# Kernel optimization log

Measured on AMD Instinct MI355X. Metric: run time of the kernel, lower is better.

## Reference

```python
import math
import jax, jax.numpy as jnp
from jax import lax
import numpy as np

D_MODEL = 1024
BATCH = 8
SEQ = 2048
DEPTH = 4
DEC_BATCH = 128
DEC_SEQ = 4
PAST_LEN = 16384

DN_HEADS = 4
DN_DK = 128
DN_DV = 128
DN_KEY_WIDTH = DN_HEADS * DN_DK
DN_VAL_WIDTH = DN_HEADS * DN_DV
DN_QKV = 2 * DN_KEY_WIDTH + DN_VAL_WIDTH
DN_CONV = 4
DN_CHUNK = 64
LRU_WIDTH = D_MODEL // 2
LRU_BLOCKS = 4
LRU_BW = LRU_WIDTH // LRU_BLOCKS
LRU_CONV = 4
LRU_C = 8.0
D_FF = 3 * D_MODEL
FFN_CONV = 3
NORM_EPS = 1e-6
SPLIT_SIZES = (DN_QKV, DN_VAL_WIDTH, DN_HEADS, DN_HEADS, LRU_WIDTH, LRU_WIDTH, D_MODEL, D_MODEL)
IN_COLS = sum(SPLIT_SIZES)
SPLIT_POINTS = [int(v) for v in np.cumsum(SPLIT_SIZES)[:-1]]


def rmsnorm(x, w):
    xf = x.astype(jnp.float32)
    y = xf * lax.rsqrt(jnp.mean(xf * xf, axis=-1, keepdims=True) + NORM_EPS)
    return (y * w.astype(jnp.float32)).astype(x.dtype)


def l2norm(x):
    return x * lax.rsqrt(jnp.sum(x * x, axis=-1, keepdims=True) + NORM_EPS)


def causal_dwconv(x, buf, w):
    width = w.shape[0]
    seq = x.shape[1]
    xp = jnp.concatenate([buf.astype(x.dtype), x], axis=1)
    y = xp[:, 0:seq] * w[0]
    for j in range(1, width):
        y = y + xp[:, j:j + seq] * w[j]
    return y, xp[:, xp.shape[1] - (width - 1):]


def gated_delta_rule(q, k, v, g, beta, s0):
    bsz, seq, nh, dk = q.shape
    dv = v.shape[-1]
    c = min(DN_CHUNK, seq)
    n = -(-seq // c)
    pad = n * c - seq

    def blocks(t):
        t = jnp.pad(t, [(0, 0), (0, pad)] + [(0, 0)] * (t.ndim - 2))
        t = t.reshape((bsz, n, c) + t.shape[2:])
        return jnp.swapaxes(t, 2, 3)

    q, k, v, g, beta = (blocks(t) for t in (q * (dk ** -0.5), k, v, g, beta))
    gc = jnp.cumsum(g, axis=-1)
    idx = jnp.arange(c)
    incl = idx[:, None] >= idx[None, :]
    strict = idx[:, None] > idx[None, :]
    diff = gc[..., :, None] - gc[..., None, :]
    decay = jnp.where(incl, jnp.exp(jnp.where(incl, diff, 0.0)), 0.0)
    kb = k * beta[..., None]
    vb = v * beta[..., None]
    m = jnp.where(strict, jnp.einsum('bnhid,bnhjd->bnhij', kb, k) * decay, 0.0)
    eye = jnp.eye(c, dtype=m.dtype)
    rhs = jnp.concatenate([vb, kb * jnp.exp(gc)[..., None]], axis=-1)
    sol = lax.linalg.triangular_solve(m + eye, rhs, left_side=True, lower=True, unit_diagonal=True)
    u, w = sol[..., :dv], sol[..., dv:]
    attn = jnp.einsum('bnhid,bnhjd->bnhij', q, k) * decay
    qg = q * jnp.exp(gc)[..., None]
    kd = k * jnp.exp(gc[..., -1:] - gc)[..., None]
    glast = jnp.exp(gc[..., -1])

    def step(s, xs):
        u_i, w_i, qg_i, attn_i, kd_i, gl_i = xs
        v_new = u_i - jnp.einsum('bhck,bhkv->bhcv', w_i, s)
        o_i = jnp.einsum('bhck,bhkv->bhcv', qg_i, s) + jnp.einsum('bhij,bhjv->bhiv', attn_i, v_new)
        s = s * gl_i[..., None, None] + jnp.einsum('bhck,bhcv->bhkv', kd_i, v_new)
        return s, o_i

    xs = tuple(jnp.moveaxis(t, 1, 0) for t in (u, w, qg, attn, kd, glast))
    s_final, o = lax.scan(step, s0, xs)
    o = jnp.transpose(o, (1, 0, 3, 2, 4)).reshape(bsz, n * c, nh, dv)[:, :seq]
    return o, s_final


def _linear_combine(left, right):
    a_l, b_l = left
    a_r, b_r = right
    return a_l * a_r, a_r * b_l + b_r


def rg_lru(xb, h0, wa, ba, wx, bx, lam, start_pos):
    f32 = jnp.float32
    bsz, seq, width = xb.shape
    xf = xb.astype(f32)
    xblk = xf.reshape(bsz, seq, LRU_BLOCKS, LRU_BW)
    r = jax.nn.sigmoid(jnp.einsum('blnc,ncd->blnd', xblk, wa.astype(f32)).reshape(bsz, seq, width) + ba.astype(f32))
    i = jax.nn.sigmoid(jnp.einsum('blnc,ncd->blnd', xblk, wx.astype(f32)).reshape(bsz, seq, width) + bx.astype(f32))
    log_a = -LRU_C * r * jax.nn.softplus(-lam.astype(f32))
    a = jnp.exp(log_a)
    mult = jnp.sqrt(-jnp.expm1(2.0 * log_a))
    pos = start_pos + jnp.arange(seq)
    mult = jnp.where((pos == 0)[None, :, None], 1.0, mult)
    b = mult * i * xf
    b = jnp.concatenate([b[:, :1] + a[:, :1] * h0.astype(f32)[:, None], b[:, 1:]], axis=1)
    _, h = lax.associative_scan(_linear_combine, (a, b), axis=1)
    return h, h[:, -1]


def hybrid_layer(x, dn_buf, dn_s, lru_buf, lru_h, ffn_buf, lw, start_pos):
    (norm1_w, w_in, dn_conv_w, dn_A_log, dn_dt_bias, dn_norm_w, lru_conv_w, lru_conv_b,
     lru_wa, lru_ba, lru_wx, lru_bx, lru_lambda, w_branch_a, w_branch_b, w_o,
     norm2_w, ffn_w_in, ffn_conv_w, ffn_w_down) = lw
    f32 = jnp.float32
    bsz, seq, _ = x.shape
    h = rmsnorm(x, norm1_w)
    proj = jnp.einsum('bld,dc->blc', h, w_in)
    qkv, z, a_in, b_in, lru_x, lru_y, gate_a, gate_b = jnp.split(proj, SPLIT_POINTS, axis=-1)

    qkv, new_dn_buf = causal_dwconv(qkv, dn_buf, dn_conv_w)
    qkv = jax.nn.silu(qkv).astype(f32)
    q, k, v = jnp.split(qkv, [DN_KEY_WIDTH, 2 * DN_KEY_WIDTH], axis=-1)
    q = l2norm(q.reshape(bsz, seq, DN_HEADS, DN_DK))
    k = l2norm(k.reshape(bsz, seq, DN_HEADS, DN_DK))
    v = v.reshape(bsz, seq, DN_HEADS, DN_DV)
    beta = jax.nn.sigmoid(b_in.astype(f32))
    g = -jnp.exp(dn_A_log.astype(f32)) * jax.nn.softplus(a_in.astype(f32) + dn_dt_bias.astype(f32))
    o, new_s = gated_delta_rule(q, k, v, g, beta, dn_s.astype(f32))
    zf = z.astype(f32).reshape(bsz, seq, DN_HEADS, DN_DV)
    o = rmsnorm(o, dn_norm_w) * jax.nn.silu(zf)
    o_a = o.reshape(bsz, seq, DN_VAL_WIDTH).astype(x.dtype)

    xc, new_lru_buf = causal_dwconv(lru_x, lru_buf, lru_conv_w)
    xc = xc + lru_conv_b
    hseq, new_h = rg_lru(xc, lru_h, lru_wa, lru_ba, lru_wx, lru_bx, lru_lambda, start_pos)
    o_b = (hseq * jax.nn.gelu(lru_y.astype(f32), approximate=True)).astype(x.dtype)

    br_a = jnp.einsum('blc,cd->bld', o_a, w_branch_a)
    br_b = jnp.einsum('blc,cd->bld', o_b, w_branch_b)
    merged = jax.nn.sigmoid(gate_a) * br_a + jax.nn.sigmoid(gate_b) * br_b
    x = x + jnp.einsum('bld,de->ble', merged, w_o)

    h2 = rmsnorm(x, norm2_w)
    gu = jnp.einsum('bld,df->blf', h2, ffn_w_in)
    gate, up = jnp.split(gu, [D_FF], axis=-1)
    gate, new_ffn_buf = causal_dwconv(gate, ffn_buf, ffn_conv_w)
    x = x + jnp.einsum('blf,fd->bld', jax.nn.gelu(gate, approximate=True) * up, ffn_w_down)
    return (x, new_dn_buf, new_s.astype(dn_s.dtype), new_lru_buf, new_h.astype(lru_h.dtype), new_ffn_buf)


def run_trunk(x, dn_buf, dn_s, lru_buf, lru_h, ffn_buf, weights, final_norm_w, start_pos):
    outs = ([], [], [], [], [])
    for l in range(DEPTH):
        lw = tuple(w[l] for w in weights)
        x, *new = hybrid_layer(x, dn_buf[l], dn_s[l], lru_buf[l], lru_h[l], ffn_buf[l], lw, start_pos)
        for lst, s in zip(outs, new):
            lst.append(s)
    y = rmsnorm(x, final_norm_w)
    return (y, jnp.stack(outs[0]), jnp.stack(outs[1]), jnp.stack(outs[2]), jnp.stack(outs[3]), jnp.stack(outs[4]))


def setup_inputs(seed: int = 0) -> dict:
    key = jax.random.key(seed)
    ks = jax.random.split(key, 32)
    f32 = jnp.float32

    def nrm(k, shape, scale):
        return jax.random.normal(k, shape, f32) * scale

    dt = jnp.exp(jax.random.uniform(ks[11], (DEPTH, DN_HEADS), f32, math.log(1e-3), math.log(1e-1)))
    u = jax.random.uniform(ks[19], (DEPTH, LRU_WIDTH), f32, 0.9, 0.999)
    s = u ** (1.0 / LRU_C)
    return {
        'x_prompt': nrm(ks[0], (BATCH, SEQ, D_MODEL), 1.0),
        'x_sample': nrm(ks[1], (DEC_BATCH, DEC_SEQ, D_MODEL), 1.0),
        'state_dn_conv': nrm(ks[2], (DEPTH, DEC_BATCH, DN_CONV - 1, DN_QKV), 1.0),
        'state_dn': nrm(ks[3], (DEPTH, DEC_BATCH, DN_HEADS, DN_DK, DN_DV), 0.3),
        'state_lru_conv': nrm(ks[4], (DEPTH, DEC_BATCH, LRU_CONV - 1, LRU_WIDTH), 1.0),
        'state_lru': nrm(ks[5], (DEPTH, DEC_BATCH, LRU_WIDTH), 1.0),
        'state_ffn_conv': nrm(ks[6], (DEPTH, DEC_BATCH, FFN_CONV - 1, D_FF), 1.0),
        'norm1_w': 1.0 + nrm(ks[7], (DEPTH, D_MODEL), 0.02),
        'w_in': nrm(ks[8], (DEPTH, D_MODEL, IN_COLS), D_MODEL ** -0.5),
        'dn_conv_w': nrm(ks[9], (DEPTH, DN_CONV, DN_QKV), DN_CONV ** -0.5),
        'dn_A_log': jnp.log(jax.random.uniform(ks[10], (DEPTH, DN_HEADS), f32, 1.0, 16.0)),
        'dn_dt_bias': dt + jnp.log(-jnp.expm1(-dt)),
        'dn_norm_w': 1.0 + nrm(ks[12], (DEPTH, DN_DV), 0.02),
        'lru_conv_w': nrm(ks[13], (DEPTH, LRU_CONV, LRU_WIDTH), LRU_CONV ** -0.5),
        'lru_conv_b': nrm(ks[14], (DEPTH, LRU_WIDTH), 0.02),
        'lru_wa': nrm(ks[15], (DEPTH, LRU_BLOCKS, LRU_BW, LRU_BW), LRU_BW ** -0.5),
        'lru_ba': nrm(ks[16], (DEPTH, LRU_WIDTH), 0.02),
        'lru_wx': nrm(ks[17], (DEPTH, LRU_BLOCKS, LRU_BW, LRU_BW), LRU_BW ** -0.5),
        'lru_bx': nrm(ks[18], (DEPTH, LRU_WIDTH), 0.02),
        'lru_lambda': jnp.log(s) - jnp.log1p(-s),
        'w_branch_a': nrm(ks[20], (DEPTH, DN_VAL_WIDTH, D_MODEL), DN_VAL_WIDTH ** -0.5),
        'w_branch_b': nrm(ks[21], (DEPTH, LRU_WIDTH, D_MODEL), LRU_WIDTH ** -0.5),
        'w_o': nrm(ks[22], (DEPTH, D_MODEL, D_MODEL), D_MODEL ** -0.5),
        'norm2_w': 1.0 + nrm(ks[23], (DEPTH, D_MODEL), 0.02),
        'ffn_w_in': nrm(ks[24], (DEPTH, D_MODEL, 2 * D_FF), D_MODEL ** -0.5),
        'ffn_conv_w': nrm(ks[25], (DEPTH, FFN_CONV, D_FF), FFN_CONV ** -0.5),
        'ffn_w_down': nrm(ks[26], (DEPTH, D_FF, D_MODEL), D_FF ** -0.5),
        'final_norm_w': 1.0 + nrm(ks[27], (D_MODEL,), 0.02),
    }


def reference(x_prompt, x_sample, state_dn_conv, state_dn, state_lru_conv, state_lru, state_ffn_conv,
              norm1_w, w_in, dn_conv_w, dn_A_log, dn_dt_bias, dn_norm_w, lru_conv_w, lru_conv_b,
              lru_wa, lru_ba, lru_wx, lru_bx, lru_lambda, w_branch_a, w_branch_b, w_o,
              norm2_w, ffn_w_in, ffn_conv_w, ffn_w_down, final_norm_w):
    weights = (norm1_w, w_in, dn_conv_w, dn_A_log, dn_dt_bias, dn_norm_w, lru_conv_w, lru_conv_b,
               lru_wa, lru_ba, lru_wx, lru_bx, lru_lambda, w_branch_a, w_branch_b, w_o,
               norm2_w, ffn_w_in, ffn_conv_w, ffn_w_down)
    lead = (DEPTH, BATCH)
    z_dn_conv = jnp.zeros(lead + state_dn_conv.shape[2:], state_dn_conv.dtype)
    z_dn = jnp.zeros(lead + state_dn.shape[2:], state_dn.dtype)
    z_lru_conv = jnp.zeros(lead + state_lru_conv.shape[2:], state_lru_conv.dtype)
# ... rest of the reference not shown
```

## Files before the change

### kernel.hip

```cpp
#include <hip/hip_runtime.h>
#include <hip/hip_cooperative_groups.h>
#include <cstdio>
#include <cstdint>
namespace cg = cooperative_groups;

#define LAS __attribute__((address_space(3)))
#define DEV __device__ __forceinline__
typedef unsigned short bf16_t;
typedef short bf16x8 __attribute__((ext_vector_type(8)));
typedef float f32x4 __attribute__((ext_vector_type(4)));
typedef float f32x2 __attribute__((ext_vector_type(2)));
typedef unsigned u32x4 __attribute__((ext_vector_type(4)));
typedef unsigned u32x2 __attribute__((ext_vector_type(2)));

constexpr int D = 1024, NBATCH = 8, SEQ = 2048, DEPTH = 4, SBATCH = 128, SSEQ = 4;
constexpr int MP = NBATCH * SEQ, MS = SBATCH * SSEQ, M = MP + MS;
constexpr int NPROJ = 5376;
constexpr int DFF = 3072;
constexpr int NSLOT = 16;
constexpr int C_QKV = 0, C_Z = 1536, C_LX = 2048, C_LY = 2560, C_GA = 3072, C_GB = 4096, C_AIN = 5120, C_BIN = 5124;
constexpr size_t O_YP = 0, O_YS = 16777216, O_PDC = 17301504, O_PDN = 17448960, O_PLC = 19546112, O_PL = 19595264, O_PFC = 19611648,
                 O_SDC = 19808256, O_SDN = 22167552, O_SLC = 55721984, O_SL = 56508416, O_SFC = 56770560, O_END = 59916288;
constexpr size_t MiB = 1u << 20;
constexpr size_t WS_SSQ = 1 * MiB, WS_GB = 3 * MiB, WS_WB = 4 * MiB, WB_STRIDE = 34 * MiB;
constexpr size_t WS_XF = 72 * MiB, WS_XB = 138 * MiB, WS_PROJ = 171 * MiB, WS_QKVN = 345 * MiB, WS_WP = 347 * MiB, WS_QGP = 363 * MiB, WS_KDP = 379 * MiB, WS_UTP = 395 * MiB, WS_ATP = 411 * MiB;
constexpr size_t WS_CSA = 419 * MiB, WS_CSH = 420 * MiB, WS_GL = 420 * MiB + 786432, WS_OAB = 421 * MiB;
constexpr size_t WS_MERGED = 347 * MiB, WS_HB = 171 * MiB, WS_Z = 454 * MiB, WS_END = 460 * MiB;
constexpr size_t WO_WIN = 0, WO_WAB = 11 * MiB, WO_WO = 13 * MiB, WO_WFF = 15 * MiB, WO_WDN = 27 * MiB, WO_LWA = 33 * MiB, WO_LWX = 33 * MiB + 131072;
constexpr int LDS_BYTES = 147456;

DEV float bf2f(unsigned short b) { return __uint_as_float(((unsigned)b) << 16); }
DEV unsigned f2bf(float f) { unsigned u = __float_as_uint(f); return (u + 0x7fffu + ((u >> 16) & 1u)) >> 16; }
DEV unsigned pk2(float lo, float hi) { return f2bf(lo) | (f2bf(hi) << 16); }
DEV float sigm(float x) { return 1.f / (1.f + __expf(-x)); }
DEV float siluf_(float x) { return x / (1.f + __expf(-x)); }
DEV float gelu_t(float x) { const float u = 1.5957691216f * (x + 0.044715f * x * x * x); return x / (1.f + __expf(-u)); }
DEV float neg_expm1(float x) {
    const float pz = x * (1.f + x * (0.5f + x * (0.16666667f + x * (0.041666668f + x * (0.0083333338f + x * 0.0013888889f)))));
    return x > -0.3f ? -pz : 1.f - __expf(x);
}
DEV float softplus_(float x) { return fmaxf(x, 0.f) + log1pf(__expf(-fabsf(x))); }
DEV float wave_sum(float v) {
#pragma unroll
    for (int o = 1; o < 64; o <<= 1) v += __shfl_xor(v, o);
    return v;
}
DEV void unpack8(const u32x4 w, float (&f)[8]) {
    f[0] = __uint_as_float(w.x << 16); f[1] = __uint_as_float(w.x & 0xffff0000u); f[2] = __uint_as_float(w.y << 16); f[3] = __uint_as_float(w.y & 0xffff0000u);
    f[4] = __uint_as_float(w.z << 16); f[5] = __uint_as_float(w.z & 0xffff0000u); f[6] = __uint_as_float(w.w << 16); f[7] = __uint_as_float(w.w & 0xffff0000u);
}
DEV u32x4 pack8(const float (&f)[8]) { u32x4 w; w.x = pk2(f[0], f[1]); w.y = pk2(f[2], f[3]); w.z = pk2(f[4], f[5]); w.w = pk2(f[6], f[7]); return w; }

struct Params { const float* in[28]; float* out; unsigned char* ws; };
enum { I_XP = 0, I_XS, I_SDC, I_SDN, I_SLC, I_SL, I_SFC, I_N1, I_WIN, I_DCW, I_ALOG, I_DTB, I_DNW, I_LCW, I_LCB, I_LWA, I_LBA, I_LWX, I_LBX, I_LAM, I_WBA, I_WBB, I_WO, I_N2, I_WFF, I_FCW, I_WDN, I_FNW };

namespace pg8 {
constexpr int BM = 256, BK = 64, HALF = 128, HTB = HALF * BK * 2, STAGE_BYTES = 8 * HTB, NXCD = 8, WGM = 8;
__host__ __device__ __forceinline__ int lds_byte(int r, int c) { const int st = (r >> 4) * 2 + (c >> 5), rr = r & 15, cc = c & 31, ob = rr * 64 + cc * 2; return st * 1024 + (ob ^ (((ob >> 9) & 1) << 5)); }
__host__ __device__ __forceinline__ void stage_rc(int b, int& R, int& C) { const int st = b / 1024, sb = b % 1024, swz = sb ^ (((sb >> 9) & 1) << 5); R = (st >> 1) * 16 + swz / 64; C = (st & 1) * 32 + (swz % 64) / 2; }
__host__ __device__ __forceinline__ int perm32(int rho) { const int n = rho >> 4, i = rho & 15; return 8 * (i >> 2) + 4 * n + (i & 3); }
// ... 183 lines not shown
    DEV void operator()(const f32x4 (&acc)[2][2][4][2], const Unit& u, int wr, int wc, int fr, int fq) const {
        const int row0 = u.pm * BM + wr * 64 + fr, col0 = u.pn * BM + wc * 32 + 4 * fq;
#pragma unroll
        for (int ai = 0; ai < 2; ++ai) {
            u32x2 xin[4][2][2];
#pragma unroll
            for (int m = 0; m < 4; ++m)
#pragma unroll
                for (int bj = 0; bj < 2; ++bj)
#pragma unroll
                    for (int n = 0; n < 2; ++n) xin[m][bj][n] = *(const u32x2*)(XB + (size_t)(row0 + ai * HALF + m * 16) * D + col0 + bj * HALF + n * 16);
#pragma unroll
            for (int m = 0; m < 4; ++m) {
                const int row = row0 + ai * HALF + m * 16;
                bf16_t* br = XB + (size_t)row * D + col0;
                float ss = 0.f;
#pragma unroll
                for (int bj = 0; bj < 2; ++bj)
#pragma unroll
                    for (int n = 0; n < 2; ++n) {
                        const u32x2 xi = xin[m][bj][n];
                        const float x0 = __uint_as_float(xi.x << 16) + acc[ai][bj][m][n][0], x1 = __uint_as_float(xi.x & 0xffff0000u) + acc[ai][bj][m][n][1];
                        const float x2 = __uint_as_float(xi.y << 16) + acc[ai][bj][m][n][2], x3 = __uint_as_float(xi.y & 0xffff0000u) + acc[ai][bj][m][n][3];
                        u32x2 w; w.x = cvt_pk_bf16(x0, x1); w.y = cvt_pk_bf16(x2, x3); *(u32x2*)(br + bj * HALF + n * 16) = w;
                        const float r0 = __uint_as_float(w.x << 16), r1 = __uint_as_float(w.x & 0xffff0000u), r2 = __uint_as_float(w.y << 16), r3 = __uint_as_float(w.y & 0xffff0000u);
                        ss += (r0 * r0 + r1 * r1) + (r2 * r2 + r3 * r3);
                    }
                ss += __shfl_xor(ss, 16); ss += __shfl_xor(ss, 32);
                if (fq == 0) ssq[(size_t)row * NSLOT + u.pn * 4 + wc] = ss;
            }
        }
    }
};
struct EpiPartial {
    static constexpr bool PERM = false;
    float* Z;
    DEV void operator()(const f32x4 (&acc)[2][2][4][2], const Unit& u, int wr, int wc, int fr, int fq) const {
        const int row0 = u.pm * BM - MP + wr * 64 + fr, col0 = u.pn * BM + wc * 32 + 4 * fq;
        float* zb = Z + (size_t)u.kh * MS * D;
#pragma unroll
        for (int ai = 0; ai < 2; ++ai)
#pragma unroll
            for (int m = 0; m < 4; ++m)
#pragma unroll
                for (int bj = 0; bj < 2; ++bj)
#pragma unroll
                    for (int n = 0; n < 2; ++n) *(f32x4*)(zb + (size_t)(row0 + ai * HALF + m * 16) * D + col0 + bj * HALF + n * 16) = acc[ai][bj][m][n];
    }
};
}

#define XB_TMO      128
#define XB_XCNT(j)  (256  + 64 * (j))
#define XB_XSUB(j)  (1280 + 64 * (j))
#define XB_XGEN(j)  (2304 + 64 * (j))
#define XB_TOP      3328
#define XB_TOPGEN   3392
#define XCD_BAR_WORDS 3456
#define XB_SPIN_CAP (1u << 20)
DEV unsigned xb_ld(unsigned* p)              { return __hip_atomic_load(p, __ATOMIC_RELAXED, __HIP_MEMORY_SCOPE_AGENT); }
DEV unsigned xb_add(unsigned* p, unsigned v) { return __hip_atomic_fetch_add(p, v, __ATOMIC_RELAXED, __HIP_MEMORY_SCOPE_AGENT); }
DEV unsigned xb_xcc_id() { return (unsigned)__builtin_amdgcn_s_getreg((3 << 11) | 20) & 0xFu; }
#define XB_SPIN(cond, bar) do { unsigned _sp = 0; while (cond) { __builtin_amdgcn_s_sleep(1); \
    if ((++_sp & 255u) == 0u) { if (xb_ld(&(bar)[XB_TMO])) break; if (_sp > XB_SPIN_CAP) { atomicAdd(&(bar)[XB_TMO], 1u); break; } } } } while (0)
struct XcdBarrier { unsigned* bar; unsigned x; volatile LAS unsigned* st; };
DEV XcdBarrier xcd_barrier_post(unsigned* bar, volatile LAS unsigned* st) {
// ... 38 lines not shown
            XB_SPIN(xb_ld(&bar[XB_XGEN(b.x)]) == gen, bar);
            __builtin_amdgcn_fence(__ATOMIC_ACQUIRE, "agent");
            asm volatile("s_waitcnt vmcnt(0)" ::: "memory");
        }
    }
    __syncthreads();
}

struct Ctx {
    const Params* p;
    unsigned char* ws;
    float* SSQ; float* GB; float* XF; bf16_t* XB; bf16_t* PROJ; bf16_t* QKVN; bf16_t* OAB; bf16_t* MERGED; bf16_t* HB;
    bf16_t *WP, *QGP, *KDP, *UTP, *ATP; float *CSA, *CSH, *GL;
    int tid, lane, wave, G, bid;
};
DEV unsigned char* wbuf(const Ctx& c, int l) { return c.ws + WS_WB + (size_t)(l & 1) * WB_STRIDE; }
DEV Ctx mk(const Params& prm) {
    Ctx c; c.p = &prm;
    size_t zoff = 0; asm volatile("" : "+s"(zoff)); unsigned char* w = prm.ws + zoff; c.ws = w;
    c.SSQ = (float*)(w + WS_SSQ); c.GB = (float*)(w + WS_GB); c.XF = (float*)(w + WS_XF); c.XB = (bf16_t*)(w + WS_XB);
    c.PROJ = (bf16_t*)(w + WS_PROJ); c.QKVN = (bf16_t*)(w + WS_QKVN);
    c.WP = (bf16_t*)(w + WS_WP); c.QGP = (bf16_t*)(w + WS_QGP); c.KDP = (bf16_t*)(w + WS_KDP); c.UTP = (bf16_t*)(w + WS_UTP); c.ATP = (bf16_t*)(w + WS_ATP);
    c.CSA = (float*)(w + WS_CSA); c.CSH = (float*)(w + WS_CSH); c.GL = (float*)(w + WS_GL);
    c.OAB = (bf16_t*)(w + WS_OAB); c.MERGED = (bf16_t*)(w + WS_MERGED); c.HB = (bf16_t*)(w + WS_HB);
    int tid = threadIdx.x; asm volatile("" : "+v"(tid));
    c.tid = tid; c.lane = tid & 63; c.wave = __builtin_amdgcn_readfirstlane(tid >> 6); c.G = gridDim.x; c.bid = blockIdx.x;
    return c;
}

DEV void tr_item(const float* W, int Nsrc, const float* kscale, bf16_t* WT, int ldk, int k0, int n0, int mode, LAS float* scr, int lane) {
    const int n = n0 + (lane & 31);
    int src = n;
    if (mode == 1) src = (n < 2048) ? n : (n < 5120 ? n + 8 : (n < 5128 ? n - 5120 + 2048 : -1));
#pragma unroll 8
    for (int i = 0; i < 32; ++i) { const int kk = 2 * i + (lane >> 5); float v = 0.f;
        if (src >= 0) v = W[(size_t)(k0 + kk) * Nsrc + src];
        if (kscale) v *= kscale[k0 + kk];
        scr[kk * 33 + (lane & 31)] = v; }
    asm volatile("s_waitcnt lgkmcnt(0)" ::: "memory");
    const int cch = lane & 7;
#pragma unroll
    for (int j = 0; j < 4; ++j) { const int nn = (lane >> 3) + 8 * j; const LAS float* s = scr + (8 * cch) * 33 + nn;
        u32x4 o; o.x = pk2(s[0 * 33], s[1 * 33]); o.y = pk2(s[2 * 33], s[3 * 33]); o.z = pk2(s[4 * 33], s[5 * 33]); o.w = pk2(s[6 * 33], s[7 * 33]);
        *(u32x4*)(WT + (size_t)(n0 + nn) * ldk + k0 + 8 * cch) = o; }
    asm volatile("s_waitcnt lgkmcnt(0)" ::: "memory");
}
DEV void convert_layer(const Ctx& c, int l, int w, int nw, LAS unsigned char* lds) {
    LAS float* scr = (LAS float*)(lds + c.wave * 16384);
    unsigned char* wb = wbuf(c, l);
    const Params& p = *c.p;
    constexpr int I_IN = 16 * (NPROJ / 32), I_AB = 8 * 32, I_O = 16 * 32, I_FF = 16 * (2 * DFF / 32), I_DN = (DFF / 64) * 32, I_L = 2 * 4;
    constexpr int TOT = I_IN + 2 * I_AB + I_O + I_FF + I_DN + 8 * I_L;
    for (int it = w; it < TOT; it += nw) {
        int r = it;
        if (r < I_IN) { const int nb = NPROJ / 32; tr_item(p.in[I_WIN] + (size_t)l * D * 5128, 5128, p.in[I_N1] + l * D, (bf16_t*)(wb + WO_WIN), D, 64 * (r / nb), 32 * (r % nb), 1, scr, c.lane); continue; } r -= I_IN;
        if (r < I_AB) { tr_item(p.in[I_WBA] + (size_t)l * 512 * D, D, nullptr, (bf16_t*)(wb + WO_WAB), D, 64 * (r / 32), 32 * (r % 32), 0, scr, c.lane); continue; } r -= I_AB;
        if (r < I_AB) { tr_item(p.in[I_WBB] + (size_t)l * 512 * D, D, nullptr, (bf16_t*)(wb + WO_WAB) + 512, D, 64 * (r / 32), 32 * (r % 32), 0, scr, c.lane); continue; } r -= I_AB;
        if (r < I_O) { tr_item(p.in[I_WO] + (size_t)l * D * D, D, nullptr, (bf16_t*)(wb + WO_WO), D, 64 * (r / 32), 32 * (r % 32), 0, scr, c.lane); continue; } r -= I_O;
        if (r < I_FF) { const int nb = 2 * DFF / 32; tr_item(p.in[I_WFF] + (size_t)l * D * 2 * DFF, 2 * DFF, p.in[I_N2] + l * D, (bf16_t*)(wb + WO_WFF), D, 64 * (r / nb), 32 * (r % nb), 0, scr, c.lane); continue; } r -= I_FF;
        if (r < I_DN) { tr_item(p.in[I_WDN] + (size_t)l * DFF * D, D, nullptr, (bf16_t*)(wb + WO_WDN), DFF, 64 * (r / 32), 32 * (r % 32), 0, scr, c.lane); continue; } r -= I_DN;
        { const int mat = r / I_L, rr = r % I_L, blk = mat & 3, which = mat >> 2;
          const float* W = (which ? p.in[I_LWX] : p.in[I_LWA]) + (size_t)(l * 4 + blk) * 16384;
          bf16_t* WT = (bf16_t*)(wb + (which ? WO_LWX : WO_LWA)) + blk * 16384;
          tr_item(W, 128, nullptr, WT, 128, 64 * (rr / 4), 32 * (rr % 4), 0, scr, c.lane); }
    }
}

DEV void x_prologue(const Ctx& c) {
    const int gw = c.bid * 8 + c.wave, NGW = c.G * 8;
    for (int row = gw; row < M; row += NGW) {
        const float* src = row < MP ? c.p->in[I_XP] + (size_t)row * D : c.p->in[I_XS] + (size_t)(row - MP) * D;
        float ss = 0.f;
#pragma unroll
        for (int j = 0; j < 4; ++j) { const f32x4 v = *(const f32x4*)(src + j * 256 + c.lane * 4);
            u32x2 w; w.x = pk2(v[0], v[1]); w.y = pk2(v[2], v[3]); *(u32x2*)(c.XB + (size_t)row * D + j * 256 + c.lane * 4) = w;
            const float r0 = __uint_as_float(w.x << 16), r1 = __uint_as_float(w.x & 0xffff0000u), r2 = __uint_as_float(w.y << 16), r3 = __uint_as_float(w.y & 0xffff0000u);
            ss += (r0 * r0 + r1 * r1) + (r2 * r2 + r3 * r3); }
        ss = wave_sum(ss);
        if (c.lane < NSLOT) c.SSQ[(size_t)row * NSLOT + c.lane] = (c.lane == 0) ? ss : 0.f;
    }
}

DEV void dn_prep_rows(const Ctx& c, int l) {
    const Params& p = *c.p;
    const int gw = c.bid * 8 + c.wave, NGW = c.G * 8, lane = c.lane;
    const float* cw = p.in[I_DCW] + (size_t)l * 4 * 1536;
    for (int row = MP + gw; row < M; row += NGW) {
        const int sb = (row - MP) >> 2, pos = (row - MP) & 3; const float* hist = p.in[I_SDC] + (size_t)(l * SBATCH + sb) * 3 * 1536;
#pragma unroll
        for (int ch = 0; ch < 3; ++ch) {
            const int col = ch * 512 + lane * 8;
            float a[8];
// ... 556 lines not shown
        rpart[kg * 128 + v] = (r0 + r1) + (r2 + r3);
        if (tid < 256) { qk[((t + 1) & 1) * 256 + tid] = pre; if (t + 2 < ntok) pre = bf2f(c.QKVN[(size_t)(row + 2 - MP) * 1536 + qcol]); }
        __syncthreads();
        const float r = (rpart[v] + rpart[128 + v]) + (rpart[256 + v] + rpart[384 + v]);
        const float eg = __expf(g), dd = beta * (vv - eg * r);
        float o0 = 0.f, o1 = 0.f, o2 = 0.f, o3 = 0.f;
#pragma unroll
        for (int i = 0; i < 32; i += 4) { const f32x4 kk = *(const LAS f32x4*)(cur + 128 + 32 * kg + i), qq = *(const LAS f32x4*)(cur + 32 * kg + i);
            S[i] = eg * S[i] + kk[0] * dd; S[i + 1] = eg * S[i + 1] + kk[1] * dd; S[i + 2] = eg * S[i + 2] + kk[2] * dd; S[i + 3] = eg * S[i + 3] + kk[3] * dd;
            o0 += qq[0] * S[i]; o1 += qq[1] * S[i + 1]; o2 += qq[2] * S[i + 2]; o3 += qq[3] * S[i + 3]; }
        opart[kg * 128 + v] = (o0 + o1) + (o2 + o3);
        if (tid < 128 && t > 0) {
            const float ss = ssb[((t - 1) & 1) * 2] + ssb[((t - 1) & 1) * 2 + 1];
            const float rs = rsqrtf(ss * (1.f / 128.f) + 1e-6f);
            const float z = bf2f(c.PROJ[(size_t)(row - 1) * NPROJ + C_Z + h * 128 + v]);
            c.OAB[(size_t)(row - 1) * D + h * 128 + v] = (bf16_t)f2bf(o_prev * rs * nw * siluf_(z));
        }
        __syncthreads();
        if (tid < 128) { o_prev = (opart[v] + opart[128 + v]) + (opart[256 + v] + opart[384 + v]); const float s2 = wave_sum(o_prev * o_prev); if (lane == 0) ssb[(t & 1) * 2 + wave] = s2; }
    }
    __syncthreads();
    if (tid < 128) {
        const int t = ntok - 1, row = row0 + t;
        const float ss = ssb[(t & 1) * 2] + ssb[(t & 1) * 2 + 1];
        const float rs = rsqrtf(ss * (1.f / 128.f) + 1e-6f);
        const float z = bf2f(c.PROJ[(size_t)row * NPROJ + C_Z + h * 128 + v]);
        c.OAB[(size_t)row * D + h * 128 + v] = (bf16_t)f2bf(o_prev * rs * nw * siluf_(z));
    }
#pragma unroll
    for (int i = 0; i < 32; ++i) Sout[(size_t)(32 * kg + i) * 128 + v] = S[i];
    __syncthreads();
}

DEV void ffn_act(const Ctx& c, int l) {
    const Params& p = *c.p;
    const int GT = c.G * 512;
    for (int idx = c.bid * 512 + c.tid; idx < (M / 16) * 384; idx += GT) {
        const int rg = idx / 384, cg_ = idx - rg * 384, f0 = cg_ * 8, row0 = rg * 16;
        float w0[8], w1[8], w2[8], g1[8], g2[8];
        { const float* fw = p.in[I_FCW] + (size_t)l * 3 * DFF + f0;
#pragma unroll
          for (int e = 0; e < 8; ++e) { w0[e] = fw[e]; w1[e] = fw[DFF + e]; w2[e] = fw[2 * DFF + e]; g1[e] = 0.f; g2[e] = 0.f; } }
        if (row0 < MP && (row0 & (SEQ - 1)) != 0) { unpack8(*(const u32x4*)(c.HB + (size_t)(row0 - 1) * 2 * DFF + f0), g1); unpack8(*(const u32x4*)(c.HB + (size_t)(row0 - 2) * 2 * DFF + f0), g2); }
#pragma unroll
        for (int rb = 0; rb < 2; ++rb) {
            u32x4 gr[8], ur[8];
#pragma unroll
            for (int r = 0; r < 8; ++r) { const int row = row0 + rb * 8 + r; gr[r] = *(const u32x4*)(c.HB + (size_t)row * 2 * DFF + f0); ur[r] = *(const u32x4*)(c.HB + (size_t)row * 2 * DFF + DFF + f0); }
#pragma unroll
            for (int r = 0; r < 8; ++r) {
                const int row = row0 + rb * 8 + r;
                int pos, sb = 0;
                if (row < MP) pos = row & (SEQ - 1); else { sb = (row - MP) >> 2; pos = (row - MP) & 3;
                    if (pos == 0) { const float* st = p.in[I_SFC] + (size_t)(l * SBATCH + sb) * 2 * DFF + f0;
#pragma unroll
                        for (int e = 0; e < 8; ++e) { g2[e] = st[e]; g1[e] = st[DFF + e]; } } }
                float g0[8], u[8], o[8];
                unpack8(gr[r], g0); unpack8(ur[r], u);
#pragma unroll
                for (int e = 0; e < 8; ++e) { const float y = w0[e] * g2[e] + w1[e] * g1[e] + w2[e] * g0[e]; o[e] = gelu_t(y) * u[e]; }
                *(u32x4*)(c.HB + (size_t)row * 2 * DFF + DFF + f0) = pack8(o);
                float* dst = nullptr;
                if (row < MP) { if (pos >= SEQ - 2) dst = p.out + O_PFC + ((size_t)(l * NBATCH + (row >> 11)) * 2 + (pos - (SEQ - 2))) * DFF + f0; }
                else if (pos >= 2) dst = p.out + O_SFC + ((size_t)(l * SBATCH + sb) * 2 + (pos - 2)) * DFF + f0;
                if (dst) { *(f32x4*)dst = (f32x4){g0[0], g0[1], g0[2], g0[3]}; *(f32x4*)(dst + 4) = (f32x4){g0[4], g0[5], g0[6], g0[7]}; }
#pragma unroll
                for (int e = 0; e < 8; ++e) { g2[e] = g1[e]; g1[e] = g0[e]; }
            }
        }
    }
}

DEV void sample_fixup(const Ctx& c) {
    const int gw = c.bid * 8 + c.wave, NGW = c.G * 8;
    const float* Z = (const float*)(c.ws + WS_Z);
    for (int r = gw; r < MS; r += NGW) {
        const int row = MP + r; float ss = 0.f;
#pragma unroll
        for (int j = 0; j < 4; ++j) {
            const size_t o = (size_t)r * D + j * 256 + c.lane * 4;
            const f32x4 z = (*(const f32x4*)(Z + o) + *(const f32x4*)(Z + (size_t)MS * D + o)) + *(const f32x4*)(Z + (size_t)2 * MS * D + o);
            const u32x2 xi = *(const u32x2*)(c.XB + (size_t)row * D + j * 256 + c.lane * 4);
            const float x0 = __uint_as_float(xi.x << 16) + z[0], x1 = __uint_as_float(xi.x & 0xffff0000u) + z[1], x2 = __uint_as_float(xi.y << 16) + z[2], x3 = __uint_as_float(xi.y & 0xffff0000u) + z[3];
            u32x2 w; w.x = pk2(x0, x1); w.y = pk2(x2, x3); *(u32x2*)(c.XB + (size_t)row * D + j * 256 + c.lane * 4) = w;
            const float r0 = __uint_as_float(w.x << 16), r1 = __uint_as_float(w.x & 0xffff0000u), r2 = __uint_as_float(w.y << 16), r3 = __uint_as_float(w.y & 0xffff0000u);
            ss += (r0 * r0 + r1 * r1) + (r2 * r2 + r3 * r3);
        }
        ss = wave_sum(ss);
        if (c.lane < NSLOT) c.SSQ[(size_t)row * NSLOT + c.lane] = (c.lane == 0) ? ss : 0.f;
    }
}

DEV void final_norm(const Ctx& c) {
    const int gw = c.bid * 8 + c.wave, NGW = c.G * 8;
    const float* fw = c.p->in[I_FNW];
    for (int row = gw; row < M; row += NGW) {
        float s = 0.f;
#pragma unroll
        for (int k = 0; k < NSLOT; ++k) s += c.SSQ[(size_t)row * NSLOT + k];
        const float rs = rsqrtf(s * (1.f / 1024.f) + 1e-6f);
#pragma unroll
// ... 17 lines not shown

    for (int l = 0; l < DEPTH; ++l) {
        { const Ctx c = mk(prm); unsigned char* wb = wbuf(c, l);
          pg8::Gemm g{c.XB, (const bf16_t*)(wb + WO_WIN), D, D, D}; pg8::StaticOrder S; S.init(M, NPROJ, c.G, c.bid);
          pg8::EpiScaleBf16 E{c.PROJ, NPROJ, c.SSQ};
          pg8::gemm_phase<pg8::EpiScaleBf16, pg8::StaticOrder, 0>(lds, g, S, E); }
        xcd_barrier(xbar);
        { const Ctx c = mk(prm); for (int it = c.bid; it < NBATCH * 32 * 4; it += c.G) dn_chunk_prep(c, l, it, lds); }
        { const Ctx c = mk(prm); lru_items(c, l, c.bid, c.G, (MP / 64) * 4, 0, lds); }
        { const Ctx c = mk(prm); dn_prep_rows(c, l); }
        xcd_barrier(xbar);
        { const Ctx c = mk(prm);
        if (c.bid < 32) {
            dn_chunk_scan(c, l, c.bid >> 2, c.bid & 3, lds);
        } else {
            const int nb = c.G - 32, ob = c.bid - 32;
            lru_items(c, l, ob, nb, (M / 64) * 4, 1, lds);
            for (int it = ob; it < SBATCH * 4; it += nb) { const int sb = it >> 2, h = it & 3; const size_t so = (size_t)((l * SBATCH + sb) * 4 + h) * 16384;
                dn_scan_item(c, l, MP + sb * 4, 4, h, prm.in[I_SDN] + so, prm.out + O_SDN + so, lds); }
        } }
        xcd_barrier(xbar);
        { const Ctx c = mk(prm); unsigned char* wb = wbuf(c, l);
          pg8::Gemm g{c.OAB, (const bf16_t*)(wb + WO_WAB), D, D, 512}; pg8::TwoHalfOrder S; S.init(M, D, c.G, c.bid);
          pg8::EpiMerge E{c.MERGED, c.PROJ};
          pg8::gemm_phase<pg8::EpiMerge, pg8::TwoHalfOrder, 1>(lds, g, S, E); }
        xcd_barrier(xbar);
        { const Ctx c = mk(prm); unsigned char* wb = wbuf(c, l);
          pg8::Gemm g{c.MERGED, (const bf16_t*)(wb + WO_WO), D, D, D}; pg8::StaticOrder S; S.init(M, D, c.G, c.bid);
          pg8::EpiResid E{c.XB, c.SSQ};
          pg8::gemm_phase<pg8::EpiResid, pg8::StaticOrder, 0>(lds, g, S, E); }
        xcd_barrier(xbar);
        { const Ctx c = mk(prm); unsigned char* wb = wbuf(c, l);
          pg8::Gemm g{c.XB, (const bf16_t*)(wb + WO_WFF), D, D, D}; pg8::StaticOrder S; S.init(M, 2 * DFF, c.G, c.bid);
          pg8::EpiScaleBf16 E{c.HB, 2 * DFF, c.SSQ};
          pg8::gemm_phase<pg8::EpiScaleBf16, pg8::StaticOrder, 0>(lds, g, S, E); }
        xcd_barrier(xbar);
        { const Ctx c = mk(prm); ffn_act(c, l); }
        xcd_barrier(xbar);
        { const Ctx c = mk(prm); unsigned char* wb = wbuf(c, l);
          pg8::Gemm g{c.HB + DFF, (const bf16_t*)(wb + WO_WDN), 2 * DFF, DFF, DFF}; pg8::StaticOrder S; S.init(MP, D, c.G, c.bid);
          pg8::EpiResid E{c.XB, c.SSQ};
          pg8::gemm_phase<pg8::EpiResid, pg8::StaticOrder, 0>(lds, g, S, E); }
        { const Ctx c = mk(prm); unsigned char* wb = wbuf(c, l);
          pg8::Gemm g{c.HB + DFF, (const bf16_t*)(wb + WO_WDN), 2 * DFF, DFF, 1024}; pg8::SampleSplitOrder S{c.G, c.bid};
          pg8::EpiPartial E{(float*)(c.ws + WS_Z)};
          pg8::gemm_phase<pg8::EpiPartial, pg8::SampleSplitOrder, 2>(lds, g, S, E);
          if (l + 1 < DEPTH && c.bid >= 24) convert_layer(c, l + 1, (c.bid - 24) * 8 + c.wave, (c.G - 24) * 8, lds); }
        xcd_barrier(xbar);
        { const Ctx c = mk(prm); sample_fixup(c); }
        xcd_barrier(xbar);
    }
    { const Ctx c = mk(prm); final_norm(c); }
}

extern "C" void kernel_launch(void* const* d_in, const int* in_sizes, int n_in, void* d_out, int out_size, void* d_ws, size_t ws_size, hipStream_t stream) {
    static int grid = 0;
    if (grid == 0) {
        if (n_in != 28 || (size_t)out_size != O_END || ws_size < WS_END) { fprintf(stderr, "kernel_launch: unexpected shapes n_in %d out %d ws %zu\n", n_in, out_size, ws_size); grid = -1; return; }
        int dev = 0, cus = 0, per_cu = 0;
        (void)hipGetDevice(&dev);
        (void)hipDeviceGetAttribute(&cus, hipDeviceAttributeMultiprocessorCount, dev);
        (void)hipFuncSetAttribute((const void*)mega, hipFuncAttributeMaxDynamicSharedMemorySize, LDS_BYTES);
        (void)hipOccupancyMaxActiveBlocksPerMultiprocessor(&per_cu, (const void*)mega, 512, LDS_BYTES);
        fprintf(stderr, "kernel_launch: cus %d per_cu %d ws %zu\n", cus, per_cu, ws_size);
        grid = cus;
    }
    if (grid < 0) return;
    (void)hipMemsetAsync(d_ws, 0, 16384, stream);
    Params p{};
    for (int i = 0; i < 28; ++i) p.in[i] = (const float*)d_in[i];
    p.out = (float*)d_out; p.ws = (unsigned char*)d_ws;
    void* args[] = {&p};
    hipError_t e = hipLaunchCooperativeKernel((const void*)mega, dim3(grid), dim3(512), args, LDS_BYTES, stream);
    if (e != hipSuccess) fprintf(stderr, "kernel_launch: cooperative launch failed: %s\n", hipGetErrorString(e));
}
```

Before: 4.829 ms.

## Fuse FFN conv-gelu-gate activation into up-projection GEMM epilogue

```diff
diff --git a/kernel.hip b/kernel.hip
--- a/kernel.hip
+++ b/kernel.hip
@@ -25,7 +25,7 @@
 constexpr size_t WS_SSQ = 1 * MiB, WS_GB = 3 * MiB, WS_WB = 4 * MiB, WB_STRIDE = 34 * MiB;
 constexpr size_t WS_XF = 72 * MiB, WS_XB = 138 * MiB, WS_PROJ = 171 * MiB, WS_QKVN = 345 * MiB, WS_WP = 347 * MiB, WS_QGP = 363 * MiB, WS_KDP = 379 * MiB, WS_UTP = 395 * MiB, WS_ATP = 411 * MiB;
 constexpr size_t WS_CSA = 419 * MiB, WS_CSH = 420 * MiB, WS_GL = 420 * MiB + 786432, WS_OAB = 421 * MiB;
-constexpr size_t WS_MERGED = 347 * MiB, WS_HB = 171 * MiB, WS_Z = 454 * MiB, WS_END = 460 * MiB;
+constexpr size_t WS_MERGED = 347 * MiB, WS_HB = 171 * MiB, WS_Z = 454 * MiB, WS_RAWG = 460 * MiB, WS_RAWU = 467 * MiB, WS_END = 471 * MiB;
 constexpr size_t WO_WIN = 0, WO_WAB = 11 * MiB, WO_WO = 13 * MiB, WO_WFF = 15 * MiB, WO_WDN = 27 * MiB, WO_LWA = 33 * MiB, WO_LWX = 33 * MiB + 131072;
 constexpr int LDS_BYTES = 147456;
 
@@ -275,6 +275,76 @@
         }
     }
 };
+DEV float dpp_ror1(float v) { return __int_as_float(__builtin_amdgcn_update_dpp(0, __float_as_int(v), 0x121, 0xf, 0xf, false)); }
+DEV float dpp_ror2(float v) { return __int_as_float(__builtin_amdgcn_update_dpp(0, __float_as_int(v), 0x122, 0xf, 0xf, false)); }
+struct EpiAct {
+    static constexpr bool PERM = true;
+    bf16_t* ACT; const float* ssq; bf16_t* RAWG; bf16_t* RAWU; const float* cw; const float* st; float* outS;
+    DEV void operator()(const f32x4 (&acc)[2][2][4][2], const Unit& u, int wr, int wc, int fr_in, int fq_in) const {
+        int fr = fr_in, fq = fq_in; asm volatile("" : "+v"(fr), "+v"(fq));
+        const int row0 = u.pm * BM + wr * 64 + fr, f0 = u.pn * HALF + wc * 32 + 8 * fq;
+        const bool sample = u.pm >= MP / BM;
+        float w0[8], w1[8], w2[8];
+#pragma unroll
+        for (int ai = 0; ai < 2; ++ai) {
+            float rs[4];
+#pragma unroll
+            for (int hm = 0; hm < 2; ++hm) {
+                f32x4 sv[2][4];
+#pragma unroll
+                for (int i = 0; i < 2; ++i)
+#pragma unroll
+                    for (int k = 0; k < 4; ++k) sv[i][k] = *(const f32x4*)(ssq + (size_t)(row0 + ai * HALF + (2 * hm + i) * 16) * NSLOT + 4 * k);
+#pragma unroll
+                for (int i = 0; i < 2; ++i) { const f32x4 s4 = (sv[i][0] + sv[i][1]) + (sv[i][2] + sv[i][3]); rs[2 * hm + i] = rsqrtf(((s4[0] + s4[1]) + (s4[2] + s4[3])) * (1.f / 1024.f) + 1e-6f); }
+                __builtin_amdgcn_sched_barrier(0);
+            }
+            if (ai == 0) { const f32x4 a0 = *(const f32x4*)(cw + f0), a1 = *(const f32x4*)(cw + f0 + 4), b0 = *(const f32x4*)(cw + DFF + f0), b1 = *(const f32x4*)(cw + DFF + f0 + 4), c0 = *(const f32x4*)(cw + 2 * DFF + f0), c1 = *(const f32x4*)(cw + 2 * DFF + f0 + 4);
+#pragma unroll
+                for (int e = 0; e < 4; ++e) { w0[e] = a0[e]; w0[e + 4] = a1[e]; w1[e] = b0[e]; w1[e + 4] = b1[e]; w2[e] = c0[e]; w2[e + 4] = c1[e]; } }
+            float p1[8], p2[8];
+#pragma unroll
+            for (int e = 0; e < 8; ++e) { p1[e] = 0.f; p2[e] = 0.f; }
+#pragma unroll
+            for (int m = 0; m < 4; ++m) {
+                const int row = row0 + ai * HALF + m * 16;
+                const int pos = fr & 3, sb = (row - MP) >> 2;
+                u32x2 pkA[2], pkG[2], pkU[2];
+#pragma unroll
+                for (int hh = 0; hh < 2; ++hh) {
+                    float gm[4], g1[4], g2[4], a[4], upv[4];
+#pragma unroll
+                    for (int e4 = 0; e4 < 4; ++e4) {
+                        const int e = 4 * hh + e4;
+                        gm[e4] = acc[ai][0][m][hh][e4] * rs[m];
+                        const float r1c = dpp_ror1(gm[e4]), r2c = dpp_ror2(gm[e4]);
+                        g1[e4] = fr >= 1 ? r1c : p1[e]; g2[e4] = fr >= 2 ? r2c : p2[e];
+                        p1[e] = r1c; p2[e] = r2c;
+                    }
+                    if (sample) {
+                        if (pos < 2) {
+                            const f32x4 pp = *(const f32x4*)(st + (size_t)(sb * 2) * DFF + f0 + 4 * hh), qq = *(const f32x4*)(st + (size_t)(sb * 2 + 1) * DFF + f0 + 4 * hh);
+#pragma unroll
+                            for (int e4 = 0; e4 < 4; ++e4) { if (pos == 0) { g1[e4] = qq[e4]; g2[e4] = pp[e4]; } else g2[e4] = qq[e4]; }
+                        } else *(f32x4*)(outS + (size_t)(sb * 2 + (pos - 2)) * DFF + f0 + 4 * hh) = (f32x4){gm[0], gm[1], gm[2], gm[3]};
+                    }
+#pragma unroll
+                    for (int e4 = 0; e4 < 4; ++e4) { const int e = 4 * hh + e4; upv[e4] = acc[ai][1][m][hh][e4] * rs[m]; a[e4] = gelu_t(w0[e] * g2[e4] + w1[e] * g1[e4] + w2[e] * gm[e4]) * upv[e4]; }
+                    pkA[hh].x = cvt_pk_bf16(a[0], a[1]); pkA[hh].y = cvt_pk_bf16(a[2], a[3]);
+                    pkG[hh].x = cvt_pk_bf16(gm[0], gm[1]); pkG[hh].y = cvt_pk_bf16(gm[2], gm[3]);
+                    pkU[hh].x = cvt_pk_bf16(upv[0], upv[1]); pkU[hh].y = cvt_pk_bf16(upv[2], upv[3]);
+                    __builtin_amdgcn_sched_barrier(0);
+                }
+                const u32x4 wa = {pkA[0].x, pkA[0].y, pkA[1].x, pkA[1].y}, wg = {pkG[0].x, pkG[0].y, pkG[1].x, pkG[1].y}, wu = {pkU[0].x, pkU[0].y, pkU[1].x, pkU[1].y};
+                const bool fix = !sample && m == 0 && fr < 2;
+                if (fix) { *(u32x4*)(RAWG + (size_t)((row >> 6) * 4 + fr) * DFF + f0) = wg; *(u32x4*)(RAWU + (size_t)((row >> 6) * 2 + fr) * DFF + f0) = wu; }
+                else *(u32x4*)(ACT + (size_t)row * DFF + f0) = wa;
+                if (!sample && m == 3 && fr >= 14) *(u32x4*)(RAWG + (size_t)((row >> 6) * 4 + 2 + (fr - 14)) * DFF + f0) = wg;
+                __builtin_amdgcn_sched_barrier(0);
+            }
+        }
+    }
+};
 struct EpiPartial {
     static constexpr bool PERM = false;
     float* Z;
@@ -379,6 +449,7 @@
     const int n = n0 + (lane & 31);
     int src = n;
     if (mode == 1) src = (n < 2048) ? n : (n < 5120 ? n + 8 : (n < 5128 ? n - 5120 + 2048 : -1));
+    if (mode == 2) src = ((n >> 7) & 1) * DFF + (n >> 8) * 128 + (n & 127);
 #pragma unroll 8
     for (int i = 0; i < 32; ++i) { const int kk = 2 * i + (lane >> 5); float v = 0.f;
         if (src >= 0) v = W[(size_t)(k0 + kk) * Nsrc + src];
@@ -404,7 +475,7 @@
         if (r < I_AB) { tr_item(p.in[I_WBA] + (size_t)l * 512 * D, D, nullptr, (bf16_t*)(wb + WO_WAB), D, 64 * (r / 32), 32 * (r % 32), 0, scr, c.lane); continue; } r -= I_AB;
         if (r < I_AB) { tr_item(p.in[I_WBB] + (size_t)l * 512 * D, D, nullptr, (bf16_t*)(wb + WO_WAB) + 512, D, 64 * (r / 32), 32 * (r % 32), 0, scr, c.lane); continue; } r -= I_AB;
         if (r < I_O) { tr_item(p.in[I_WO] + (size_t)l * D * D, D, nullptr, (bf16_t*)(wb + WO_WO), D, 64 * (r / 32), 32 * (r % 32), 0, scr, c.lane); continue; } r -= I_O;
-        if (r < I_FF) { const int nb = 2 * DFF / 32; tr_item(p.in[I_WFF] + (size_t)l * D * 2 * DFF, 2 * DFF, p.in[I_N2] + l * D, (bf16_t*)(wb + WO_WFF), D, 64 * (r / nb), 32 * (r % nb), 0, scr, c.lane); continue; } r -= I_FF;
+        if (r < I_FF) { const int nb = 2 * DFF / 32; tr_item(p.in[I_WFF] + (size_t)l * D * 2 * DFF, 2 * DFF, p.in[I_N2] + l * D, (bf16_t*)(wb + WO_WFF), D, 64 * (r / nb), 32 * (r % nb), 2, scr, c.lane); continue; } r -= I_FF;
         if (r < I_DN) { tr_item(p.in[I_WDN] + (size_t)l * DFF * D, D, nullptr, (bf16_t*)(wb + WO_WDN), DFF, 64 * (r / 32), 32 * (r % 32), 0, scr, c.lane); continue; } r -= I_DN;
         { const int mat = r / I_L, rr = r % I_L, blk = mat & 3, which = mat >> 2;
           const float* W = (which ? p.in[I_LWX] : p.in[I_LWA]) + (size_t)(l * 4 + blk) * 16384;
@@ -1027,41 +1098,28 @@
     __syncthreads();
 }
 
-DEV void ffn_act(const Ctx& c, int l) {
+DEV void ffn_fix(const Ctx& c, int l) {
     const Params& p = *c.p;
+    const bf16_t* RAWG = (const bf16_t*)(c.ws + WS_RAWG); const bf16_t* RAWU = (const bf16_t*)(c.ws + WS_RAWU);
     const int GT = c.G * 512;
-    for (int idx = c.bid * 512 + c.tid; idx < (M / 16) * 384; idx += GT) {
-        const int rg = idx / 384, cg_ = idx - rg * 384, f0 = cg_ * 8, row0 = rg * 16;
-        float w0[8], w1[8], w2[8], g1[8], g2[8];
+    for (int idx = c.bid * 512 + c.tid; idx < (MP / 64) * 2 * 384; idx += GT) {
+        const int cg_ = idx % 384, rr = (idx / 384) & 1, grp = idx / 768, f0 = cg_ * 8, row = grp * 64 + rr;
+        const bool seqstart = (grp & 31) == 0;
+        float w0[8], w1[8], w2[8], g0[8], g1[8], g2[8], u[8], o[8];
         { const float* fw = p.in[I_FCW] + (size_t)l * 3 * DFF + f0;
 #pragma unroll
           for (int e = 0; e < 8; ++e) { w0[e] = fw[e]; w1[e] = fw[DFF + e]; w2[e] = fw[2 * DFF + e]; g1[e] = 0.f; g2[e] = 0.f; } }
-        if (row0 < MP && (row0 & (SEQ - 1)) != 0) { unpack8(*(const u32x4*)(c.HB + (size_t)(row0 - 1) * 2 * DFF + f0), g1); unpack8(*(const u32x4*)(c.HB + (size_t)(row0 - 2) * 2 * DFF + f0), g2); }
-#pragma unroll
-        for (int rb = 0; rb < 2; ++rb) {
-            u32x4 gr[8], ur[8];
-#pragma unroll
-            for (int r = 0; r < 8; ++r) { const int row = row0 + rb * 8 + r; gr[r] = *(const u32x4*)(c.HB + (size_t)row * 2 * DFF + f0); ur[r] = *(const u32x4*)(c.HB + (size_t)row * 2 * DFF + DFF + f0); }
-#pragma unroll
-            for (int r = 0; r < 8; ++r) {
-                const int row = row0 + rb * 8 + r;
-                int pos, sb = 0;
-                if (row < MP) pos = row & (SEQ - 1); else { sb = (row - MP) >> 2; pos = (row - MP) & 3;
-                    if (pos == 0) { const float* st = p.in[I_SFC] + (size_t)(l * SBATCH + sb) * 2 * DFF + f0;
-#pragma unroll
-                        for (int e = 0; e < 8; ++e) { g2[e] = st[e]; g1[e] = st[DFF + e]; } } }
-                float g0[8], u[8], o[8];
-                unpack8(gr[r], g0); unpack8(ur[r], u);
-#pragma unroll
-                for (int e = 0; e < 8; ++e) { const float y = w0[e] * g2[e] + w1[e] * g1[e] + w2[e] * g0[e]; o[e] = gelu_t(y) * u[e]; }
-                *(u32x4*)(c.HB + (size_t)row * 2 * DFF + DFF + f0) = pack8(o);
-                float* dst = nullptr;
-                if (row < MP) { if (pos >= SEQ - 2) dst = p.out + O_PFC + ((size_t)(l * NBATCH + (row >> 11)) * 2 + (pos - (SEQ - 2))) * DFF + f0; }
-                else if (pos >= 2) dst = p.out + O_SFC + ((size_t)(l * SBATCH + sb) * 2 + (pos - 2)) * DFF + f0;
-                if (dst) { *(f32x4*)dst = (f32x4){g0[0], g0[1], g0[2], g0[3]}; *(f32x4*)(dst + 4) = (f32x4){g0[4], g0[5], g0[6], g0[7]}; }
-#pragma unroll
-                for (int e = 0; e < 8; ++e) { g2[e] = g1[e]; g1[e] = g0[e]; }
-            }
+        unpack8(*(const u32x4*)(RAWG + (size_t)(grp * 4 + rr) * DFF + f0), g0);
+        unpack8(*(const u32x4*)(RAWU + (size_t)(grp * 2 + rr) * DFF + f0), u);
+        if (rr) { unpack8(*(const u32x4*)(RAWG + (size_t)(grp * 4) * DFF + f0), g1); if (!seqstart) unpack8(*(const u32x4*)(RAWG + (size_t)((grp - 1) * 4 + 3) * DFF + f0), g2); }
+        else if (!seqstart) { unpack8(*(const u32x4*)(RAWG + (size_t)((grp - 1) * 4 + 3) * DFF + f0), g1); unpack8(*(const u32x4*)(RAWG + (size_t)((grp - 1) * 4 + 2) * DFF + f0), g2); }
+#pragma unroll
+        for (int e = 0; e < 8; ++e) o[e] = gelu_t(w0[e] * g2[e] + w1[e] * g1[e] + w2[e] * g0[e]) * u[e];
+        *(u32x4*)(c.HB + (size_t)row * DFF + f0) = pack8(o);
+        if ((grp & 31) == 31) {
+            float gl_[8]; unpack8(*(const u32x4*)(RAWG + (size_t)(grp * 4 + 2 + rr) * DFF + f0), gl_);
+            float* dst = p.out + O_PFC + ((size_t)(l * NBATCH + (grp >> 5)) * 2 + rr) * DFF + f0;
+            *(f32x4*)dst = (f32x4){gl_[0], gl_[1], gl_[2], gl_[3]}; *(f32x4*)(dst + 4) = (f32x4){gl_[4], gl_[5], gl_[6], gl_[7]};
         }
     }
 }
@@ -1145,17 +1203,17 @@
         xcd_barrier(xbar);
         { const Ctx c = mk(prm); unsigned char* wb = wbuf(c, l);
           pg8::Gemm g{c.XB, (const bf16_t*)(wb + WO_WFF), D, D, D}; pg8::StaticOrder S; S.init(M, 2 * DFF, c.G, c.bid);
-          pg8::EpiScaleBf16 E{c.HB, 2 * DFF, c.SSQ};
-          pg8::gemm_phase<pg8::EpiScaleBf16, pg8::StaticOrder, 0>(lds, g, S, E); }
+          pg8::EpiAct E{c.HB, c.SSQ, (bf16_t*)(c.ws + WS_RAWG), (bf16_t*)(c.ws + WS_RAWU), prm.in[I_FCW] + (size_t)l * 3 * DFF, prm.in[I_SFC] + (size_t)l * SBATCH * 2 * DFF, prm.out + O_SFC + (size_t)l * SBATCH * 2 * DFF};
+          pg8::gemm_phase<pg8::EpiAct, pg8::StaticOrder, 0>(lds, g, S, E); }
         xcd_barrier(xbar);
-        { const Ctx c = mk(prm); ffn_act(c, l); }
+        { const Ctx c = mk(prm); ffn_fix(c, l); }
         xcd_barrier(xbar);
         { const Ctx c = mk(prm); unsigned char* wb = wbuf(c, l);
-          pg8::Gemm g{c.HB + DFF, (const bf16_t*)(wb + WO_WDN), 2 * DFF, DFF, DFF}; pg8::StaticOrder S; S.init(MP, D, c.G, c.bid);
+          pg8::Gemm g{c.HB, (const bf16_t*)(wb + WO_WDN), DFF, DFF, DFF}; pg8::StaticOrder S; S.init(MP, D, c.G, c.bid);
           pg8::EpiResid E{c.XB, c.SSQ};
           pg8::gemm_phase<pg8::EpiResid, pg8::StaticOrder, 0>(lds, g, S, E); }
         { const Ctx c = mk(prm); unsigned char* wb = wbuf(c, l);
-          pg8::Gemm g{c.HB + DFF, (const bf16_t*)(wb + WO_WDN), 2 * DFF, DFF, 1024}; pg8::SampleSplitOrder S{c.G, c.bid};
+          pg8::Gemm g{c.HB, (const bf16_t*)(wb + WO_WDN), DFF, DFF, 1024}; pg8::SampleSplitOrder S{c.G, c.bid};
           pg8::EpiPartial E{(float*)(c.ws + WS_Z)};
           pg8::gemm_phase<pg8::EpiPartial, pg8::SampleSplitOrder, 2>(lds, g, S, E);
           if (l + 1 < DEPTH && c.bid >= 24) convert_layer(c, l + 1, (c.bid - 24) * 8 + c.wave, (c.G - 24) * 8, lds); }
```

Result: faster. 4.607 ms (-4.6%).
